# Optimization experiments

Hardware: AMD Instinct MI355X
Metric: run time of the kernel (lower is better)

The kernel has to match this reference:

```python
"""Hybrid decoder layer with parallel head groups (Hymba-style integration).

One trunk layer over all SEQ positions, causal throughout:
  x <- x + gate_a * RMSNorm_post( W_out [ headgroup_A(h) ; headgroup_B(h) ] ),  h = adaLN(RMSNorm_pre(x), c)
  x <- x + gate_f * RMSNorm_post( SwiGLU(adaLN(RMSNorm_pre(x), c)) )
  head group A: LongNet-style dilated sliding-window attention, (window, dilation) in
                {(128,1),(512,4),(2048,16)}, merged by softmax denominators
  head group B: differential attention (Diff-Transformer)

Inputs:  x (BATCH, SEQ, D_MODEL) f32, c (BATCH, D_MODEL) f32, positions (BATCH, SEQ) int32,
         plus per-layer parameters stacked along a leading DEPTH axis.
Output:  (BATCH, SEQ, D_MODEL)
"""
import math
import jax, jax.numpy as jnp
from jax import lax

D_MODEL = 2048
BATCH = 2
SEQ = 8192
DEPTH = 1

HEAD_DIM = 128
N_HEADS_TOTAL = D_MODEL // HEAD_DIM
N_HEADS_A = N_HEADS_TOTAL // 2
N_HEADS_B = N_HEADS_TOTAL - N_HEADS_A
DIFF_QK_DIM = HEAD_DIM // 2
WIDTH_A = N_HEADS_A * HEAD_DIM
WIDTH_B = N_HEADS_B * HEAD_DIM
MIX_WIDTH = WIDTH_A + WIDTH_B
IN_PROJ_WIDTH = 3 * WIDTH_A + 3 * WIDTH_B
DILATED_PATTERNS = ((128, 1), (512, 4), (2048, 16))
D_FF = -(-8 * D_MODEL // (3 * 256)) * 256
ROPE_THETA = 10000.0
RMS_EPS = 1e-6
Q_BLOCK = 128


def rmsnorm(x, g):
    xf = x.astype(jnp.float32)
    y = xf * lax.rsqrt(jnp.mean(xf * xf, axis=-1, keepdims=True) + RMS_EPS)
    return (y * g.astype(jnp.float32)).astype(x.dtype)


def rope(x, positions):
    """Rotary on the last axis (full dim). x: (B, S, ..., E), positions: (B, S)."""
    e = x.shape[-1]
    half = e // 2
    inv = ROPE_THETA ** (-jnp.arange(half, dtype=jnp.float32) / half)
    ang = positions.astype(jnp.float32)[..., None] * inv
    ang = ang.reshape(ang.shape[:2] + (1,) * (x.ndim - 3) + (half,))
    cos, sin = jnp.cos(ang), jnp.sin(ang)
    xf = x.astype(jnp.float32)
    x1, x2 = xf[..., :half], xf[..., half:]
    return jnp.concatenate([x1 * cos - x2 * sin, x2 * cos + x1 * sin], axis=-1).astype(x.dtype)


def dilated_window_attention(q, k, v, window, dilation):
    """Causal dilated window: query t attends t, t-d, t-2d, ..., t-window.
    Keys gathered by stride: positions with equal residue mod d form a subsequence
    on which the pattern is a contiguous band of n = window/d + 1 keys, handled by
    banded blocks of n queries against (previous block, current block).
    q, k, v: (B, S, H, E) (q pre-scaled). Returns out (B, S, H, E) f32, lse (B, S, H) f32."""
    B, S, H, E = q.shape
    n = window // dilation
    L = S // dilation
    nblk = -(-L // n)
    Lp = nblk * n

    def to_blocks(a):
        a = a.reshape(B, L, dilation, H, E)
        a = jnp.pad(a, ((0, 0), (0, Lp - L), (0, 0), (0, 0), (0, 0)))
        return a.reshape(B, nblk, n, dilation, H, E)

    def with_prev(a):
        prev = jnp.pad(a, ((0, 0), (1, 0), (0, 0), (0, 0), (0, 0), (0, 0)))[:, :-1]
        return jnp.concatenate([prev, a], axis=2)

    qb = to_blocks(q)
    kc = with_prev(to_blocks(k))
    vc = with_prev(to_blocks(v))

    s = jnp.einsum('bnqrhe,bnkrhe->bnrhqk', qb, kc).astype(jnp.float32)
    qi = jnp.arange(n)[:, None]
    kj = jnp.arange(2 * n)[None, :]
    dist = qi + n - kj
    band = (dist >= 0) & (dist <= n)
    blk = jnp.arange(nblk)[:, None, None]
    mask = band[None] & ((blk > 0) | (kj[None] >= n))
    s = jnp.where(mask[None, :, None, None], s, -jnp.inf)
    m = jnp.max(s, axis=-1, keepdims=True)
    p = jnp.exp(s - m)
    den = jnp.sum(p, axis=-1)
    o = jnp.einsum('bnrhqk,bnkrhe->bnqrhe', p, vc.astype(jnp.float32))
    o = o / den.transpose(0, 1, 4, 2, 3)[..., None]
    lse = (m[..., 0] + jnp.log(den)).transpose(0, 1, 4, 2, 3)
    o = o.reshape(B, Lp, dilation, H, E)[:, :L].reshape(B, S, H, E)
    lse = lse.reshape(B, Lp, dilation, H)[:, :L].reshape(B, S, H)
    return o, lse


def dilated_mixture_attention(q, k, v):
    """LongNet mixture of dilations: per-pattern outputs weighted by their softmax denominators."""
    outs, lses = [], []
    for window, dilation in DILATED_PATTERNS:
        o, lse = dilated_window_attention(q, k, v, window, dilation)
        outs.append(o)
        lses.append(lse)
    w = jax.nn.softmax(jnp.stack(lses, axis=0), axis=0)
    return jnp.sum(w[..., None] * jnp.stack(outs, axis=0), axis=0)


def differential_attention(q, k, v, lam):
    """Causal differential attention swept over 128-query blocks.
    q, k: (B, S, 2, H, e) (two maps, q pre-scaled), v: (B, S, H, E), lam: scalar."""
    B, S, _, H, e = q.shape
    n_q = S // Q_BLOCK
    q_blocks = q.reshape(B, n_q, Q_BLOCK, 2, H, e).transpose(1, 0, 2, 3, 4, 5)
    kpos = jnp.arange(S)
    vf = v.astype(jnp.float32)

    def one_block(args):
        bi, qblk = args
        s = jnp.einsum('bqmhe,bkmhe->bmhqk', qblk, k).astype(jnp.float32)
        qpos = bi * Q_BLOCK + jnp.arange(Q_BLOCK)
        causal = kpos[None, :] <= qpos[:, None]
        s = jnp.where(causal, s, -jnp.inf)
        a = jax.nn.softmax(s, axis=-1)
        attn = a[:, 0] - lam * a[:, 1]
        return jnp.einsum('bhqk,bkhe->bqhe', attn, vf)

    out = lax.map(one_block, (jnp.arange(n_q), q_blocks))
    return out.transpose(1, 0, 2, 3, 4).reshape(B, S, H, v.shape[-1])


def setup_inputs(seed: int = 0) -> dict:
    key = jax.random.key(seed)
    ks = jax.random.split(key, 20)
    f32 = jnp.float32

    def nrm(k, shape, scale):
        return jax.random.normal(k, shape, f32) * scale

    def gain(k):
        return 1.0 + nrm(k, (DEPTH, D_MODEL), 0.05)

    x = jax.random.normal(ks[0], (BATCH, SEQ, D_MODEL), f32)
    c = jax.random.normal(ks[1], (BATCH, D_MODEL), f32)
    offset = jax.random.randint(ks[2], (BATCH, 1), 0, 4096, dtype=jnp.int32)
    positions = offset + jnp.arange(SEQ, dtype=jnp.int32)[None, :]
    return {
        "x": x,
        "c": c,
        "positions": positions,
        "w_ada": nrm(ks[3], (DEPTH, D_MODEL, 6 * D_MODEL), 0.5 * D_MODEL ** -0.5),
        "b_ada": nrm(ks[4], (DEPTH, 6 * D_MODEL), 0.02),
        "g_pre_attn": gain(ks[5]),
        "w_in": nrm(ks[6], (DEPTH, D_MODEL, IN_PROJ_WIDTH), D_MODEL ** -0.5),
        "g_out_a": 1.0 + nrm(ks[7], (DEPTH, HEAD_DIM), 0.05),
        "lambda_q1": nrm(ks[8], (DEPTH, DIFF_QK_DIM), 0.1),
        "lambda_k1": nrm(ks[9], (DEPTH, DIFF_QK_DIM), 0.1),
        "lambda_q2": nrm(ks[10], (DEPTH, DIFF_QK_DIM), 0.1),
        "lambda_k2": nrm(ks[11], (DEPTH, DIFF_QK_DIM), 0.1),
        "g_subln_b": 1.0 + nrm(ks[12], (DEPTH, HEAD_DIM), 0.05),
        "w_out": nrm(ks[13], (DEPTH, MIX_WIDTH, D_MODEL), MIX_WIDTH ** -0.5),
        "g_post_attn": gain(ks[14]),
        "g_pre_ffn": gain(ks[15]),
        "w_gate": nrm(ks[16], (DEPTH, D_MODEL, D_FF), D_MODEL ** -0.5),
        "w_up": nrm(ks[17], (DEPTH, D_MODEL, D_FF), D_MODEL ** -0.5),
        "w_down": nrm(ks[18], (DEPTH, D_FF, D_MODEL), D_FF ** -0.5),
        "g_post_ffn": gain(ks[19]),
    }


def reference(x, c, positions, w_ada, b_ada, g_pre_attn, w_in, g_out_a,
              lambda_q1, lambda_k1, lambda_q2, lambda_k2, g_subln_b, w_out,
              g_post_attn, g_pre_ffn, w_gate, w_up, w_down, g_post_ffn):
    B, S, _ = x.shape
    scale_a = HEAD_DIM ** -0.5
    scale_b = DIFF_QK_DIM ** -0.5
    for l in range(DEPTH):
        lambda_init = 0.8 - 0.6 * math.exp(-0.3 * l)
        mod = jax.nn.silu(c) @ w_ada[l] + b_ada[l]
        sh_a, sc_a, gt_a, sh_f, sc_f, gt_f = [m[:, None, :] for m in jnp.split(mod, 6, axis=-1)]

        h = rmsnorm(x, g_pre_attn[l]) * (1.0 + sc_a) + sh_a
        proj = h @ w_in[l]
        qa, ka, va, qb, kb, vb = jnp.split(proj, 6, axis=-1)

        qa = rope(qa.reshape(B, S, N_HEADS_A, HEAD_DIM), positions) * scale_a
        ka = rope(ka.reshape(B, S, N_HEADS_A, HEAD_DIM), positions)
        va = va.reshape(B, S, N_HEADS_A, HEAD_DIM)
        oa = dilated_mixture_attention(qa, ka, va).astype(x.dtype)
        oa = rmsnorm(oa, g_out_a[l])

        qb = rope(qb.reshape(B, S, 2, N_HEADS_B, DIFF_QK_DIM), positions) * scale_b
        kb = rope(kb.reshape(B, S, 2, N_HEADS_B, DIFF_QK_DIM), positions)
        vb = vb.reshape(B, S, N_HEADS_B, HEAD_DIM)
        lam = (jnp.exp(jnp.sum(lambda_q1[l].astype(jnp.float32) * lambda_k1[l].astype(jnp.float32)))
               - jnp.exp(jnp.sum(lambda_q2[l].astype(jnp.float32) * lambda_k2[l].astype(jnp.float32)))
               + lambda_init)
        ob = differential_attention(qb, kb, vb, lam).astype(x.dtype)
        ob = rmsnorm(ob, g_subln_b[l]) * (1.0 - lambda_init)

        mix = jnp.concatenate([oa.reshape(B, S, WIDTH_A), ob.reshape(B, S, WIDTH_B)], axis=-1)
        x = x + gt_a * rmsnorm(mix @ w_out[l], g_post_attn[l])

        h = rmsnorm(x, g_pre_ffn[l]) * (1.0 + sc_f) + sh_f
        f = (jax.nn.silu(h @ w_gate[l]) * (h @ w_up[l])) @ w_down[l]
        x = x + gt_f * rmsnorm(f, g_post_ffn[l])
    return x
```

## Files before the change

kernel.hip:

```cpp
#include <hip/hip_runtime.h>
#include <hip/hip_bf16.h>
#include <hip/hip_cooperative_groups.h>
#include <cstdio>
#include <cstdint>
#include <cmath>
namespace pg8 {
#define PG8_LAS __attribute__((address_space(3)))
typedef unsigned short bf16_t;
typedef short bf16x8 __attribute__((ext_vector_type(8)));
typedef float f32x4 __attribute__((ext_vector_type(4)));
typedef unsigned u32x4 __attribute__((ext_vector_type(4)));
constexpr int BM = 256, BK = 64, HALF = 128, HTB = HALF * BK * 2  , STAGE_BYTES = 8 * HTB, NXCD = 8, WGM = 8;

__host__ __device__ __forceinline__ int lds_byte(int r, int c) { const int st = (r >> 4) * 2 + (c >> 5), rr = r & 15, cc = c & 31, ob = rr * 64 + cc * 2; return st * 1024 + (ob ^ (((ob >> 9) & 1) << 5)); }
__host__ __device__ __forceinline__ void stage_rc(int b, int& R, int& C) { const int st = b / 1024, sb = b % 1024, swz = sb ^ (((sb >> 9) & 1) << 5); R = (st >> 1) * 16 + swz / 64; C = (st & 1) * 32 + (swz % 64) / 2; }
__host__ __device__ __forceinline__ int perm32(int rho) { const int n = rho >> 4, i = rho & 15; return 8 * (i >> 2) + 4 * n + (i & 3); }

struct Unit { int pm, pn; };
struct Gemm { const bf16_t* A; const bf16_t* Bt; int M, N, K; };

struct StaticOrder {
    int nM, nN, nwg, G, c;
    __host__ __device__ void init(int M, int N, int G_, int c_) { nM = M / BM; nN = N / BM; nwg = nM * nN; G = G_; c = c_; }
    __host__ __device__ bool next(int i, Unit& u) const {
// ... 112 lines not shown
    bf16_t* O; int ldc;
    __device__ __forceinline__ void operator()(const f32x4 (&acc)[2][2][4][2], const Unit& u, int wr, int wc, int fr, int fq) const {
        const int col0 = u.pn * HALF + wc * 32 + 8 * fq, row0 = u.pm * BM + wr * 64 + fr;
#pragma unroll
        for (int ai = 0; ai < 2; ++ai)
#pragma unroll
            for (int m = 0; m < 4; ++m) { f32x4 r[2];
#pragma unroll
                for (int n = 0; n < 2; ++n) { const f32x4 g = acc[ai][0][m][n], up = acc[ai][1][m][n];
#pragma unroll
                    for (int i = 0; i < 4; ++i) { const float e = __builtin_amdgcn_exp2f(-1.4426950408889634f * g[i]); r[n][i] = g[i] * __builtin_amdgcn_rcpf(1.0f + e) * up[i]; } }
                *(u32x4*)(O + (size_t)(row0 + ai * HALF + m * 16) * ldc + col0) = pack8bf(r[0], r[1]); }
    }
};
template <class Epi, class Sched, bool ALIGN_EPI = false, bool SP2 = false>
__device__ __forceinline__ void gemm_phase(PG8_LAS unsigned char* lds, const Gemm g, const Sched& S, const Epi& E) {
    const int tid = threadIdx.x, wid = __builtin_amdgcn_readfirstlane(tid >> 6), lane = tid & 63, wr = wid >> 2, wc = wid & 3, fr = lane & 15, fq = lane >> 4;
    const int K = g.K, nt = K / BK;
    unsigned voffA[2], voffB[2];
#pragma unroll
    for (int i = 0; i < 2; ++i) { int R, C; stage_rc(tid * 16 + i * 8192, R, C); const int Rb = Epi::PERM ? ((R & ~31) + perm32(R & 31)) : R;
        voffA[i] = (unsigned)(R * K + C) * 2u; voffB[i] = (unsigned)(Rb * K + C) * 2u; }
    const size_t kstep = (size_t)(BK * 2);
    const size_t hstep = (size_t)HALF * K * 2;
    const size_t tstep = 2 * hstep;
    const unsigned ldsw = (unsigned)wid * 1024u;
    const int aoff = lds_byte(wr * 64 + fr, fq * 8), boff = lds_byte(wc * 32 + fr, fq * 8);
#define PG8_SA(b, h) (((b) * 2 + (h)) * HTB)
#define PG8_SB(b, h) ((4 + (b) * 2 + (h)) * HTB)
#define PG8_STAGE(bufoff, gbase, voff) do { _Pragma("unroll") for (int _i = 0; _i < 2; ++_i) \
        __builtin_amdgcn_global_load_lds((const unsigned*)((const char*)(gbase) + (voff)[_i]), (PG8_LAS unsigned*)(lds + (bufoff) + ldsw + _i * 8192), 16, 0, 0); } while (0)
#define PG8_LDA(dst, b, h) do { _Pragma("unroll") for (int m = 0; m < 4; ++m) _Pragma("unroll") for (int k = 0; k < 2; ++k) dst[m][k] = *(const PG8_LAS bf16x8*)(lds + PG8_SA(b, h) + aoff + m * 2048 + k * 1024); } while (0)
// ... 163 lines not shown
      asm volatile("ds_read_b64_tr_b16 %0,%1 offset:%c2":"=&v"(lo[ks]):"v"(vb),"i"(d0*4096+ks*1024):"memory");
      asm volatile("ds_read_b64_tr_b16 %0,%1 offset:%c2":"=&v"(hi[ks]):"v"(vb),"i"(d0*4096+ks*1024+512):"memory");}
    asm volatile("s_waitcnt lgkmcnt(0)":::"memory");SBAR();
    #define PK(k) (bf16x8){lo[k][0],lo[k][1],lo[k][2],lo[k][3],hi[k][0],hi[k][1],hi[k][2],hi[k][3]}
    o[d0]=__builtin_amdgcn_mfma_f32_32x32x16_bf16(pa0,PK(0),o[d0],0,0,0);
    o[d0]=__builtin_amdgcn_mfma_f32_32x32x16_bf16(pa1,PK(1),o[d0],0,0,0);
    o[d0]=__builtin_amdgcn_mfma_f32_32x32x16_bf16(pa2,PK(2),o[d0],0,0,0);
    o[d0]=__builtin_amdgcn_mfma_f32_32x32x16_bf16(pa3,PK(3),o[d0],0,0,0);
    #undef PK
  }
}

#ifndef ATTN_STORE16
#define ATTN_STORE16(p,v) (*(u32x4*)(p)=(v))
#endif
template<int THRL> __device__ __forceinline__ void attn_unit(int b,int h,int hv,int qb,const bf16*Q,const bf16*__restrict__ K,const bf16*__restrict__ V,bf16*O,char*shm){
  const int tid=threadIdx.x,lane=tid&63,r32=lane&31,hi=lane>>5; const int wid=__builtin_amdgcn_readfirstlane(tid>>6);
  const long rowbase=(long)b*SEQ; const int q0=qb*QB;
  const bf16*Qw=Q+(rowbase+q0+wid*QBLK)*DM+h*D;
  const bf16*Kh=K+rowbase*DM+h*D,*Vh=V+rowbase*DM+hv*D;
  const unsigned lds0=(unsigned)(uintptr_t)shm;
  float*wsf=(float*)(shm+LDS_WS)+wid*64;
  const bf16*ksrc=Kh+(long)lane*DM+wid*8;
  const bf16*vsrc=Vh+(long)(16*(wid&3)+(lane>>2))*DM+(wid>>2)*32+(lane&3)*8;
  const unsigned kdst=lds0+LDS_K+wid*1024, vdst=lds0+LDS_V+wid*1024;
  #define DMA_K(t,slot) glds16(ksrc+(long)(t)*KVBLK*DM,(unsigned)__builtin_amdgcn_readfirstlane(kdst+(slot)))
  #define DMA_V(t,slot) glds16(vsrc+(long)(t)*KVBLK*DM,(unsigned)__builtin_amdgcn_readfirstlane(vdst+(slot)))
  const int vb0=(int)(lds0+LDS_V)+((lane>>4)&1)*32+(lane&3)*8+(4*hi+((lane&15)>>2))*64;
  const char*Kbase=shm+LDS_K; bf16x8 kf[8];
  const lds_cptr shm3=(lds_cptr)shm; const lds_cptr kp0=shm3+LDS_K+hi*1024+r32*16; const lds_cptr vp0=shm3+LDS_V+((lane>>4)&1)*32+(lane&3)*8+(4*hi+((lane&15)>>2))*64;
  const int NT=(q0+QB)/KVBLK;
  DMA_K(0,0);DMA_V(0,0);DMA_K(1,SLOTB);
// ... 228 lines not shown
};
__device__ __forceinline__ int swa_jlo(int P0, int W) { const int lowk = P0 - W + 1; return lowk > 0 ? lowk / KVBLK : 0; }
#define ROW(p, k0, rr, RS) ((p) + ((unsigned)((k0) + (rr)) * (unsigned)(RS) + (unsigned)sc))
#define VMW() asm volatile("s_waitcnt vmcnt(0)" ::: "memory")
#define VMWN(n) asm volatile("s_waitcnt vmcnt(%0)" :: "i"(n) : "memory")
#define SLOAD_H(Kp, Vp, k0, RS) do { S.st_v0 = load8<TIn>(ROW(Vp, k0, sr, RS)); S.st_v1 = load8<TIn>(ROW(Vp, k0, 32 + sr, RS));              \
                         S.st_k0 = load8<TIn>(ROW(Kp, k0, sr, RS)); S.st_k1 = load8<TIn>(ROW(Kp, k0, 32 + sr, RS)); } while (0)
#define SWRITE_HK(bf) do { *(bf16x8*)(K_lds + (bf) * SHM_K + kws) = S.st_k0; *(bf16x8*)(K_lds + (bf) * SHM_K + kws + 32 * 256) = S.st_k1; } while (0)
#define SWRITE_HV(bf) do { *(bf16x8*)(V_lds + (bf) * SHM_V + vst0) = S.st_v0; *(bf16x8*)(V_lds + (bf) * SHM_V + vst1) = S.st_v1; } while (0)
#define SWRITE_H(bf) do { SWRITE_HV(bf); SWRITE_HK(bf); } while (0)
#define SLOAD_F(p, k0) do { S.sf0 = *(const f32x4*)ROW(p, k0, sr, D); S.sf1 = *(const f32x4*)(ROW(p, k0, sr, D) + 4);                \
                            S.sf2 = *(const f32x4*)ROW(p, k0, 32 + sr, D); S.sf3 = *(const f32x4*)(ROW(p, k0, 32 + sr, D) + 4); } while (0)
#define SWRITE_KF(bf) do { *(bf16x8*)(K_lds + (bf) * SHM_K + kws) = pack8(S.sf0, S.sf1); *(bf16x8*)(K_lds + (bf) * SHM_K + kws + 32 * 256) = pack8(S.sf2, S.sf3); } while (0)
#define SWRITE_VF(bf) do { *(bf16x8*)(V_lds + (bf) * SHM_V + vst0) = pack8(S.sf0, S.sf1); *(bf16x8*)(V_lds + (bf) * SHM_V + vst1) = pack8(S.sf2, S.sf3); } while (0)
template <class TIn, class TOut>
__device__ __forceinline__ void causal_swa_prime(const BlockRef<TIn, TOut>& cur, int W, char* lds, Seam<TIn>& S) {
    constexpr bool F32 = same_t<TIn, float>::v;
    const int tid = threadIdx.x, wid = __builtin_amdgcn_readfirstlane(tid >> 6), lane = tid & 63, r32 = lane & 31, hi = lane >> 5;
    const int sr = tid >> 4, sc = (tid & 15) * 8, kws = KSWZ(sr, sc * 2); char* K_lds = lds + 2 * SHM_V;
    const int kb0 = swa_jlo(cur.P0, W) * KVBLK;
    for (int d0 = 0; d0 < 8; ++d0) S.qr[d0] = load8<TIn>(cur.Q + (unsigned)(wid * QBLK + r32) * (unsigned)cur.rs + d0 * 16 + hi * 8);
    if constexpr (F32) { SLOAD_F((const float*)cur.K, kb0); VMW(); SWRITE_KF(0); SBAR(); SLOAD_F((const float*)cur.V, kb0); }
    else { SLOAD_H(cur.K, cur.V, kb0, cur.rs); VMW(); SWRITE_HK(0); }
    __syncthreads();
}
template <class TIn, class TOut>
__device__ __forceinline__ void causal_swa_block(const BlockRef<TIn, TOut>& cur, const BlockRef<TIn, TOut>& nxt, int skv, int W, char* lds, Seam<TIn>& S) {
    constexpr bool F32 = same_t<TIn, float>::v;
    const int tid = threadIdx.x, wid = __builtin_amdgcn_readfirstlane(tid >> 6), lane = tid & 63, r32 = lane & 31, hi = lane >> 5;
    const int j_lo = swa_jlo(cur.P0, W);
    int j_hi = (cur.P0 + QB - 1) / KVBLK + 1; if (j_hi > skv / KVBLK) j_hi = skv / KVBLK;
    const int NT = j_hi - j_lo;
    const int kbn = swa_jlo(nxt.P0, W) * KVBLK;
    const int qlo = cur.P0 + wid * QBLK, qm = qlo + r32 - 4 * hi;
    char* V_lds = lds; char* K_lds = lds + 2 * SHM_V;
    float* ws = (float*)(lds + 2 * SHM_V + 2 * SHM_K) + wid * 64; float* li_l = ws, * al_l = ws + 32;
    float m_reg = -1e30f, l_reg = 0; f32x16 o[4] = {};
    const int sr = tid >> 4, sc = (tid & 15) * 8, vst0 = v_st(sr, sc), vst1 = v_st(32 + sr, sc), kws = KSWZ(sr, sc * 2);
    const int vb0 = (int)(uintptr_t)V_lds + v_rd_base(lane);
    const TIn* Kh = cur.K; const TIn* Vh = cur.V;
#define RESC(a) do { if (__any((a) < 1.f)) { if (hi == 0) al_l[r32] = (a); asm volatile("s_waitcnt lgkmcnt(0)" ::: "memory");              \
                     for (int d_ = 0; d_ < 4; ++d_) for (int r = 0; r < 16; ++r) o[d_][r] *= al_l[crow(r, hi)]; } } while (0)
#define KBASE(t) ((j_lo + (t)) * KVBLK)
#define ACT(t) (KBASE(t) <= qlo + QBLK - 1 && KBASE(t) + KVBLK - 1 >= qlo - W + 1)
// ... 65 lines not shown
#undef MASKT
#undef SEAM_K0
#undef HALF_STEP
}
#undef ROW
#undef VMW
#undef VMWN
#undef SLOAD_H
#undef SWRITE_HK
#undef SWRITE_HV
#undef SWRITE_H
#undef SLOAD_F
#undef SWRITE_KF
#undef SWRITE_VF
}
namespace cg = cooperative_groups;
constexpr int NWAVES = 8;
constexpr int BATCH = 2, SEQ = 8192, DM = 2048, T = BATCH * SEQ, NIN = 6144, DFF = 5632, NGU = 2 * DFF, NMOD = 6 * DM;
constexpr float RMS_EPS = 1e-6f;
constexpr size_t MiB = 1u << 20;
constexpr size_t WS_MOD = 1 * MiB, WS_SSQ = 2 * MiB, WS_LSE = 4 * MiB, WS_CSA = 6 * MiB, WS_CSB = 14 * MiB;
constexpr size_t WS_WIN = 18 * MiB, WS_WOUT = 42 * MiB, WS_WGU = 50 * MiB, WS_WDN = 94 * MiB;
constexpr size_t WS_H = 116 * MiB, WS_OB0 = 116 * MiB, WS_OB1 = 148 * MiB, WS_H2 = 116 * MiB;
constexpr size_t WS_R = 180 * MiB;
constexpr size_t WS_QA = WS_R, WS_KA = WS_R + 32 * MiB, WS_VA = WS_R + 64 * MiB, WS_QB = WS_R + 96 * MiB, WS_KB = WS_R + 128 * MiB, WS_VB = WS_R + 160 * MiB;
constexpr size_t WS_OA = WS_R + 192 * MiB;
constexpr size_t WS_MIX = WS_R, WS_Y = WS_R + 64 * MiB, WS_ACT = WS_R, WS_F = WS_R + 176 * MiB, WS_END = WS_R + 304 * MiB;
constexpr int LDS_BYTES = 147456;

typedef unsigned short bf16;
// ... 59 lines not shown
        v4u o; o.x = pk2(s[0 * 33], s[1 * 33]); o.y = pk2(s[2 * 33], s[3 * 33]); o.z = pk2(s[4 * 33], s[5 * 33]); o.w = pk2(s[6 * 33], s[7 * 33]);
        *(v4u*)(WT + (size_t)(dst_row0 + n) * K + k0 + 8 * c) = o; }
    LDS_WAIT(); asm volatile("" ::: "memory");
}
__device__ __forceinline__ int win_dst_row(int n0) {
    const int pn = n0 >> 8, loc = n0 & 255, kind = pn >> 2; int nl = loc;
    if (kind == 0 || kind == 1) nl = 128 * ((loc >> 6) & 1) + 64 * (loc >> 7) + (loc & 63);
    else if (kind == 3 || kind == 4) nl = 128 * ((loc >> 5) & 1) + 32 * (loc >> 6) + (loc & 31);
    return pn * 256 + nl;
}

#define AIN(i) ((const float*)kargs_[(i)])
#define PHASE_PTRS() \
    typedef const void* __attribute__((address_space(4))) const kargp_t; kargp_t* kargs_ = (kargp_t*)__builtin_amdgcn_kernarg_segment_ptr(); asm volatile("" : "+s"(kargs_)); \
    unsigned char* ws = (unsigned char*)kargs_[21]; \
    int tid = threadIdx.x; asm volatile("" : "+v"(tid)); const int lane = tid & 63, wave = __builtin_amdgcn_readfirstlane(tid >> 6); \
    const int G = gridDim.x, bx = blockIdx.x; const int vcu = (bx % 8) * (G / 8) + bx / 8; \
    const int gw = bx * NWAVES + wave, NGW = G * NWAVES; (void)vcu; (void)gw; (void)NGW; (void)lane; \
    const float* x = AIN(I_X); \
    float* MOD = (float*)(ws + WS_MOD); float* SSQ = (float*)(ws + WS_SSQ); float* LSE = (float*)(ws + WS_LSE); \
    float* CSA = (float*)(ws + WS_CSA); float* CSB = (float*)(ws + WS_CSB); \
    bf16* WIN = (bf16*)(ws + WS_WIN); bf16* WOUT = (bf16*)(ws + WS_WOUT); bf16* WGU = (bf16*)(ws + WS_WGU); bf16* WDN = (bf16*)(ws + WS_WDN); \
    bf16* HB = (bf16*)(ws + WS_H); bf16* H2 = (bf16*)(ws + WS_H2); bf16* OB0 = (bf16*)(ws + WS_OB0); bf16* OB1 = (bf16*)(ws + WS_OB1); \
    bf16* QA = (bf16*)(ws + WS_QA); bf16* KA = (bf16*)(ws + WS_KA); bf16* VA = (bf16*)(ws + WS_VA); \
    bf16* QB = (bf16*)(ws + WS_QB); bf16* KB = (bf16*)(ws + WS_KB); bf16* VB = (bf16*)(ws + WS_VB); \
    bf16* OA = (bf16*)(ws + WS_OA); bf16* MIX = (bf16*)(ws + WS_MIX); float* Y = (float*)(ws + WS_Y); bf16* ACT = (bf16*)(ws + WS_ACT); float* F = (float*)(ws + WS_F); \
    (void)0
struct DiffUnit { int b, hq, hv, qb, m; };
struct DiffSched { int vcu;
  __device__ __forceinline__ bool next(int i, DiffUnit& u) const { if (i >= 8) return false; const int s = vcu & 15, bh = vcu >> 4; u.b = bh >> 3; const int h = bh & 7; u.m = (i >> 1) & 1; u.hq = u.m * 8 + h; u.hv = 2 * h + (i & 1); u.qb = (i & 4) ? 31 - s : s; return true; } };
#define RUNS(lo, hi, k) ((k) >= (lo) && (k) <= (hi))
#define RUN(k) (MODE == 0 || (MODE == 1 && RUNS(0, 2, k)) || (MODE == 2 && (k) == 3) || (MODE == 3 && (k) == 4) || (MODE == 4 && RUNS(5, 10, k)))
#define SYNC(k) (MODE == 0 || (MODE == 1 && (k) < 2) || (MODE == 4 && (k) >= 5))
template <int MODE> __global__ void __launch_bounds__(NWAVES * 64, 2) fwd_megakernel(Args args) {
    extern __shared__ __attribute__((aligned(16))) unsigned char lds[];
    if constexpr (RUN(0)) {
        PHASE_PTRS();
        const bool split = G >= 96; const int nada = 48;
        if (!split || bx < nada) {
            for (int chunk = bx; chunk < nada; chunk += (split ? nada : G)) {
                LAS float* sil = (LAS float*)lds; LAS float* red = (LAS float*)(lds + 16384);
                const float* cv = AIN(I_C);
                for (int i = tid; i < 2 * DM; i += NWAVES * 64) { const float c = cv[i]; sil[i] = c / (1.0f + __expf(-c)); }
                __syncthreads();
                const float* wa = AIN(I_WADA) + chunk * 256 + 4 * lane;
                f32x4 a0 = {0.f, 0.f, 0.f, 0.f}, a1 = {0.f, 0.f, 0.f, 0.f};
                const int kbeg = wave * 256;
#pragma unroll 1
                for (int k = kbeg; k < kbeg + 256; k += 8) {
                    f32x4 w[8];
// ... 23 lines not shown
                int r = it;
                if (r < I_IN) { const int nb = NIN / 32, kb = r / nb, n0 = (r % nb) * 32; transpose_item(AIN(I_WIN), DM, NIN, WIN, win_dst_row(n0), kb * 64, n0, scr, lane); continue; } r -= I_IN;
                if (r < I_OUT) { const int nb = DM / 32, kb = r / nb, n0 = (r % nb) * 32; transpose_item(AIN(I_WOUT), DM, DM, WOUT, n0, kb * 64, n0, scr, lane); continue; } r -= I_OUT;
                if (r < I_G) { const int nb = DFF / 32, kb = r / nb, n0 = (r % nb) * 32; transpose_item(AIN(I_WGATE), DM, DFF, WGU, (n0 >> 7) * 256 + (n0 & 127), kb * 64, n0, scr, lane); continue; } r -= I_G;
                if (r < I_G) { const int nb = DFF / 32, kb = r / nb, n0 = (r % nb) * 32; transpose_item(AIN(I_WUP), DM, DFF, WGU, (n0 >> 7) * 256 + 128 + (n0 & 127), kb * 64, n0, scr, lane); continue; } r -= I_G;
                { const int nb = DM / 32, kb = r / nb, n0 = (r % nb) * 32; transpose_item(AIN(I_WDOWN), DFF, DM, WDN, n0, kb * 64, n0, scr, lane); }
            }
            const int* pos = (const int*)AIN(I_POS);
            const int ct = cb * (NWAVES * 64) + tid, NCT = CG * NWAVES * 64;
#pragma unroll 1
            for (int i = ct; i < T * 96; i += NCT) {
                if (i < T * 64) { const int t = i >> 6, e = i & 63; float co, si; sincos_d((double)pos[t] * INV_FREQ[e], co, si); *(float2*)(CSA + (size_t)i * 2) = make_float2(co, si); }
                else { const int i2 = i - T * 64, t = i2 >> 5, e = i2 & 31; float co, si; sincos_d((double)pos[t] * INV_FREQ[2 * e], co, si); *(float2*)(CSB + (size_t)i2 * 2) = make_float2(co, si); }
            }
        }
    }
    if constexpr (SYNC(0)) cg::this_grid().sync();

    if constexpr (RUN(1)) {
        PHASE_PTRS();
        const float* g = AIN(I_GPREA);
#pragma unroll 1
        for (int m = gw; m < T; m += NGW) {
            const int b = m >> 13; const float* xr = x + (size_t)m * DM + 4 * lane; const float* sh = MOD + b * NMOD + 4 * lane; const float* sc = sh + DM;
            f32x4 v[8]; float ss = 0.f;
#pragma unroll
            for (int j = 0; j < 8; ++j) { v[j] = *(const f32x4*)(xr + 256 * j); ss += (v[j][0] * v[j][0] + v[j][1] * v[j][1]) + (v[j][2] * v[j][2] + v[j][3] * v[j][3]); }
            const float rstd = 1.0f / sqrtf(wave_sum(ss) * (1.0f / DM) + RMS_EPS);
            bf16* hr = HB + (size_t)m * DM + 4 * lane;
#pragma unroll
            for (int j = 0; j < 8; ++j) { const f32x4 gg = *(const f32x4*)(g + 4 * lane + 256 * j), s1 = *(const f32x4*)(sc + 256 * j), s0 = *(const f32x4*)(sh + 256 * j);
                const f32x4 o = (v[j] * rstd) * gg * (s1 + 1.0f) + s0; v2u w; w.x = pk2(o[0], o[1]); w.y = pk2(o[2], o[3]); *(v2u*)(hr + 256 * j) = w; }
        }
    }
    if constexpr (SYNC(1)) cg::this_grid().sync();

    if constexpr (RUN(2)) {
        PHASE_PTRS();
        pg8::Gemm gm{HB, WIN, T, NIN, DM}; pg8::StaticOrder S; S.init(T, NIN, G, bx);
        pg8::EpiInProj E{ws, attn_body::C2};
        static_assert(WS_CSA == pg8::EpiInProj::O_CSA && WS_CSB == pg8::EpiInProj::O_CSB && WS_QA == pg8::EpiInProj::O_QA && WS_KA == pg8::EpiInProj::O_KA && WS_VA == pg8::EpiInProj::O_VA && WS_QB == pg8::EpiInProj::O_QB && WS_KB == pg8::EpiInProj::O_KB && WS_VB == pg8::EpiInProj::O_VB, "workspace map");
        pg8::gemm_phase<pg8::EpiInProj, pg8::StaticOrder, true, true>((PG8_LAS unsigned char*)lds, gm, S, E);
    }
    if constexpr (SYNC(2)) cg::this_grid().sync();

    if constexpr (RUN(3) || RUN(4)) {
        PHASE_PTRS();
        using BR = swa::BlockRef<swa::bf16, swa::bf16>;
        constexpr int NIT = 16 * 96;
        auto mk = [](int id, bf16* QA_, bf16* KA_, bf16* VA_, bf16* OA_, float* LSE_) -> BR {
            const int bh = id / 96, rem = id % 96, p = rem >> 5, blk = rem & 31, sh2 = 2 * p, d = 1 << sh2, nblk = 32 >> sh2, r = blk / nblk, qb = blk % nblk;
            BR br; const size_t base = ((size_t)bh * SEQ + r) * 128, qoff = (size_t)qb * 256 * d * 128;
            br.Q = (const swa::bf16*)(QA_ + base + qoff); br.K = (const swa::bf16*)(KA_ + base); br.V = (const swa::bf16*)(VA_ + base);
            br.O = (swa::bf16*)(OA_ + (size_t)p * ((size_t)T * 1024) + base + qoff);
            br.LSE = LSE_ + (size_t)p * (16 * SEQ) + (size_t)bh * SEQ + r + (size_t)qb * 256 * d;
            br.P0 = qb * 256; br.rs = 128 * d; br.ls = d; return br;
        };
        if constexpr (RUN(3)) {
        int id = bx;
        if (id < NIT) {
            BR cur = mk(id, QA, KA, VA, OA, LSE);
            swa::Seam<swa::bf16> Sm;
            swa::causal_swa_prime<swa::bf16, swa::bf16>(cur, 129, (char*)lds, Sm);
#pragma unroll 1
            for (;;) {
                const bool last = id + G >= NIT;
                const BR nxt = last ? cur : mk(id + G, QA, KA, VA, OA, LSE);
                swa::causal_swa_block<swa::bf16, swa::bf16>(cur, nxt, SEQ, 129, (char*)lds, Sm);
                if (last) break;
                cur = nxt; id += G;
            }
        }
        }
        __syncthreads();
        if constexpr (RUN(4))
        { DiffSched S; S.vcu = vcu; DiffUnit u;
          for (int i = 0; S.next(i, u); ++i) attn_body::attn_unit<8>(u.b, u.hq, u.hv, u.qb, (const attn_body::bf16*)QB, (const attn_body::bf16*)KB, (const attn_body::bf16*)VB, (attn_body::bf16*)(u.m ? OB1 : OB0), (char*)lds); }
    }
    if constexpr (SYNC(4)) cg::this_grid().sync();

    if constexpr (RUN(5)) {
        PHASE_PTRS();
        const float lam = __expf(wave_sum(AIN(I_LQ1)[lane] * AIN(I_LK1)[lane])) - __expf(wave_sum(AIN(I_LQ2)[lane] * AIN(I_LK2)[lane])) + 0.2f;
        const int hl = lane >> 4, c = lane & 15;
        f32x4 ga0 = *(const f32x4*)(AIN(I_GOUTA) + c * 8), ga1 = *(const f32x4*)(AIN(I_GOUTA) + c * 8 + 4);
        f32x4 gb0 = *(const f32x4*)(AIN(I_GSUB) + c * 8) * 0.8f, gb1 = *(const f32x4*)(AIN(I_GSUB) + c * 8 + 4) * 0.8f;
#pragma unroll 1
        for (int t = gw; t < T; t += NGW) {
            const int b = t >> 13, s = t & 8191;
#pragma unroll
            for (int st = 0; st < 2; ++st) {
                const int head = 4 * st + hl; const size_t ro = (size_t)(b * 8 + head) * SEQ + s;
                const float l0 = LSE[ro], l1 = LSE[16 * SEQ + ro], l2 = LSE[32 * SEQ + ro];
                const float mx = fmaxf(l0, fmaxf(l1, l2)); float w0 = __expf(l0 - mx), w1 = __expf(l1 - mx), w2 = __expf(l2 - mx); const float inv = 1.0f / (w0 + w1 + w2); w0 *= inv; w1 *= inv; w2 *= inv;
// ... 11 lines not shown
#pragma unroll
            for (int st = 0; st < 2; ++st) {
                const int head = 4 * st + hl; const size_t off = (size_t)t * 1024 + head * 128 + c * 8;
                const v4u a = *(const v4u*)(OB0 + off), bq = *(const v4u*)(OB1 + off);
                float o[8];
#pragma unroll
                for (int i = 0; i < 4; ++i) { o[2 * i] = bflo(a[i]) - lam * bflo(bq[i]); o[2 * i + 1] = bfhi(a[i]) - lam * bfhi(bq[i]); }
                float ss = 0.f;
#pragma unroll
                for (int i = 0; i < 8; ++i) ss += o[i] * o[i];
                const float rstd = 1.0f / sqrtf(sum16(ss) * (1.0f / 128.0f) + RMS_EPS);
                v4u w; w.x = pk2(o[0] * rstd * gb0[0], o[1] * rstd * gb0[1]); w.y = pk2(o[2] * rstd * gb0[2], o[3] * rstd * gb0[3]); w.z = pk2(o[4] * rstd * gb1[0], o[5] * rstd * gb1[1]); w.w = pk2(o[6] * rstd * gb1[2], o[7] * rstd * gb1[3]);
                *(v4u*)(MIX + (size_t)t * DM + 1024 + head * 128 + c * 8) = w;
            }
        }
    }
    if constexpr (SYNC(5)) cg::this_grid().sync();

    if constexpr (RUN(6)) {
        PHASE_PTRS();
        pg8::Gemm gm{MIX, WOUT, T, DM, DM}; pg8::StaticOrder S; S.init(T, DM, G, bx);
        pg8::EpiF32Ssq E{Y, DM, SSQ};
        pg8::gemm_phase<pg8::EpiF32Ssq, pg8::StaticOrder, true, true>((PG8_LAS unsigned char*)lds, gm, S, E);
    }
    if constexpr (SYNC(6)) cg::this_grid().sync();

    if constexpr (RUN(7)) {
        PHASE_PTRS();
        const float* gpa = AIN(I_GPOSTA); const float* gpf = AIN(I_GPREF);
#pragma unroll 1
        for (int m = gw; m < T; m += NGW) {
            const int b = m >> 13; const float* mod = MOD + b * NMOD + 4 * lane;
            const float sq = wave_sum(lane < 32 ? SSQ[(size_t)m * 32 + lane] : 0.f);
            const float rstdy = 1.0f / sqrtf(sq * (1.0f / DM) + RMS_EPS);
            const float* yr = Y + (size_t)m * DM + 4 * lane; const float* xr = x + (size_t)m * DM + 4 * lane; float* x1r = ((float*)kargs_[20]) + (size_t)m * DM + 4 * lane;
            f32x4 v[8]; float ss = 0.f;
#pragma unroll
            for (int j = 0; j < 8; ++j) { const f32x4 yy = *(const f32x4*)(yr + 256 * j), xx = *(const f32x4*)(xr + 256 * j), gt = *(const f32x4*)(mod + 2 * DM + 256 * j), gp = *(const f32x4*)(gpa + 4 * lane + 256 * j);
                v[j] = xx + gt * ((yy * rstdy) * gp); *(f32x4*)(x1r + 256 * j) = v[j]; ss += (v[j][0] * v[j][0] + v[j][1] * v[j][1]) + (v[j][2] * v[j][2] + v[j][3] * v[j][3]); }
            const float rstd = 1.0f / sqrtf(wave_sum(ss) * (1.0f / DM) + RMS_EPS);
            bf16* hr = H2 + (size_t)m * DM + 4 * lane;
#pragma unroll
            for (int j = 0; j < 8; ++j) { const f32x4 gg = *(const f32x4*)(gpf + 4 * lane + 256 * j), s0 = *(const f32x4*)(mod + 3 * DM + 256 * j), s1 = *(const f32x4*)(mod + 4 * DM + 256 * j);
                const f32x4 o = (v[j] * rstd) * gg * (s1 + 1.0f) + s0; v2u w; w.x = pk2(o[0], o[1]); w.y = pk2(o[2], o[3]); *(v2u*)(hr + 256 * j) = w; }
        }
    }
    if constexpr (SYNC(7)) cg::this_grid().sync();

    if constexpr (RUN(8)) {
        PHASE_PTRS();
        pg8::Gemm gm{H2, WGU, T, NGU, DM}; pg8::StaticOrder S; S.init(T, NGU, G, bx);
        pg8::EpiSwiGLU E{ACT, DFF};
        pg8::gemm_phase<pg8::EpiSwiGLU, pg8::StaticOrder, true, true>((PG8_LAS unsigned char*)lds, gm, S, E);
    }
    if constexpr (SYNC(8)) cg::this_grid().sync();

    if constexpr (RUN(9)) {
        PHASE_PTRS();
        pg8::Gemm gm{ACT, WDN, T, DM, DFF}; pg8::StaticOrder S; S.init(T, DM, G, bx);
        pg8::EpiF32Ssq E{F, DM, SSQ};
        pg8::gemm_phase<pg8::EpiF32Ssq, pg8::StaticOrder, true, true>((PG8_LAS unsigned char*)lds, gm, S, E);
    }
    if constexpr (SYNC(9)) cg::this_grid().sync();

    if constexpr (RUN(10)) {
        PHASE_PTRS();
        const float* gpf = AIN(I_GPOSTF);
#pragma unroll 1
        for (int m = gw; m < T; m += NGW) {
            const int b = m >> 13; const float* mod = MOD + b * NMOD + 5 * DM + 4 * lane;
            const float sq = wave_sum(lane < 32 ? SSQ[(size_t)m * 32 + lane] : 0.f);
            const float rstdf = 1.0f / sqrtf(sq * (1.0f / DM) + RMS_EPS);
            const float* fr = F + (size_t)m * DM + 4 * lane; float* orow = ((float*)kargs_[20]) + (size_t)m * DM + 4 * lane;
#pragma unroll
            for (int j = 0; j < 8; ++j) { const f32x4 ff = *(const f32x4*)(fr + 256 * j), xx = *(const f32x4*)(orow + 256 * j), gt = *(const f32x4*)(mod + 256 * j), gp = *(const f32x4*)(gpf + 4 * lane + 256 * j);
                *(f32x4*)(orow + 256 * j) = xx + gt * ((ff * rstdf) * gp); }
        }
    }
// ... 35 lines not shown
```

Before: 2.531 ms.

## Replace cooperative grid syncs with hierarchical per-XCD atomic barrier

```diff
diff --git a/kernel.hip b/kernel.hip
--- a/kernel.hip
+++ b/kernel.hip
@@ -1,3 +1,6 @@
+#ifndef MK_MULTI_LAUNCH
+#define MK_ONE_LAUNCH 1
+#endif
 #include <hip/hip_runtime.h>
 #include <hip/hip_bf16.h>
 #include <hip/hip_cooperative_groups.h>
@@ -150,8 +153,8 @@
     }
 };
 template <class Epi, class Sched, bool ALIGN_EPI = false, bool SP2 = false>
-__device__ __forceinline__ void gemm_phase(PG8_LAS unsigned char* lds, const Gemm g, const Sched& S, const Epi& E) {
-    const int tid = threadIdx.x, wid = __builtin_amdgcn_readfirstlane(tid >> 6), lane = tid & 63, wr = wid >> 2, wc = wid & 3, fr = lane & 15, fq = lane >> 4;
+__device__ __forceinline__ void gemm_phase(PG8_LAS unsigned char* lds, const Gemm g, const Sched& S, const Epi& E, const int tid_in) {
+    const int tid = tid_in, wid = __builtin_amdgcn_readfirstlane(tid >> 6), lane = tid & 63, wr = wid >> 2, wc = wid & 3, fr = lane & 15, fq = lane >> 4;
     const int K = g.K, nt = K / BK;
     unsigned voffA[2], voffB[2];
 #pragma unroll
@@ -345,8 +348,8 @@
 #ifndef ATTN_STORE16
 #define ATTN_STORE16(p,v) (*(u32x4*)(p)=(v))
 #endif
-template<int THRL> __device__ __forceinline__ void attn_unit(int b,int h,int hv,int qb,const bf16*Q,const bf16*__restrict__ K,const bf16*__restrict__ V,bf16*O,char*shm){
-  const int tid=threadIdx.x,lane=tid&63,r32=lane&31,hi=lane>>5; const int wid=__builtin_amdgcn_readfirstlane(tid>>6);
+template<int THRL> __device__ __forceinline__ void attn_unit(int b,int h,int hv,int qb,const bf16*Q,const bf16*__restrict__ K,const bf16*__restrict__ V,bf16*O,char*shm,const int tid_in){
+  const int tid=tid_in,lane=tid&63,r32=lane&31,hi=lane>>5; const int wid=__builtin_amdgcn_readfirstlane(tid>>6);
   const long rowbase=(long)b*SEQ; const int q0=qb*QB;
   const bf16*Qw=Q+(rowbase+q0+wid*QBLK)*DM+h*D;
   const bf16*Kh=K+rowbase*DM+h*D,*Vh=V+rowbase*DM+hv*D;
@@ -605,9 +608,9 @@
 #define SWRITE_KF(bf) do { *(bf16x8*)(K_lds + (bf) * SHM_K + kws) = pack8(S.sf0, S.sf1); *(bf16x8*)(K_lds + (bf) * SHM_K + kws + 32 * 256) = pack8(S.sf2, S.sf3); } while (0)
 #define SWRITE_VF(bf) do { *(bf16x8*)(V_lds + (bf) * SHM_V + vst0) = pack8(S.sf0, S.sf1); *(bf16x8*)(V_lds + (bf) * SHM_V + vst1) = pack8(S.sf2, S.sf3); } while (0)
 template <class TIn, class TOut>
-__device__ __forceinline__ void causal_swa_prime(const BlockRef<TIn, TOut>& cur, int W, char* lds, Seam<TIn>& S) {
+__device__ __forceinline__ void causal_swa_prime(const BlockRef<TIn, TOut>& cur, int W, char* lds, Seam<TIn>& S, const int tid_in) {
     constexpr bool F32 = same_t<TIn, float>::v;
-    const int tid = threadIdx.x, wid = __builtin_amdgcn_readfirstlane(tid >> 6), lane = tid & 63, r32 = lane & 31, hi = lane >> 5;
+    const int tid = tid_in, wid = __builtin_amdgcn_readfirstlane(tid >> 6), lane = tid & 63, r32 = lane & 31, hi = lane >> 5;
     const int sr = tid >> 4, sc = (tid & 15) * 8, kws = KSWZ(sr, sc * 2); char* K_lds = lds + 2 * SHM_V;
     const int kb0 = swa_jlo(cur.P0, W) * KVBLK;
     for (int d0 = 0; d0 < 8; ++d0) S.qr[d0] = load8<TIn>(cur.Q + (unsigned)(wid * QBLK + r32) * (unsigned)cur.rs + d0 * 16 + hi * 8);
@@ -616,9 +619,9 @@
     __syncthreads();
 }
 template <class TIn, class TOut>
-__device__ __forceinline__ void causal_swa_block(const BlockRef<TIn, TOut>& cur, const BlockRef<TIn, TOut>& nxt, int skv, int W, char* lds, Seam<TIn>& S) {
+__device__ __forceinline__ void causal_swa_block(const BlockRef<TIn, TOut>& cur, const BlockRef<TIn, TOut>& nxt, int skv, int W, char* lds, Seam<TIn>& S, const int tid_in) {
     constexpr bool F32 = same_t<TIn, float>::v;
-    const int tid = threadIdx.x, wid = __builtin_amdgcn_readfirstlane(tid >> 6), lane = tid & 63, r32 = lane & 31, hi = lane >> 5;
+    const int tid = tid_in, wid = __builtin_amdgcn_readfirstlane(tid >> 6), lane = tid & 63, r32 = lane & 31, hi = lane >> 5;
     const int j_lo = swa_jlo(cur.P0, W);
     int j_hi = (cur.P0 + QB - 1) / KVBLK + 1; if (j_hi > skv / KVBLK) j_hi = skv / KVBLK;
     const int NT = j_hi - j_lo;
@@ -714,6 +717,76 @@
 #undef SWRITE_KF
 #undef SWRITE_VF
 }
+#define LAS __attribute__((address_space(3)))
+#define RLX_AGENT __ATOMIC_RELAXED, __HIP_MEMORY_SCOPE_AGENT
+#define XB_TMO      128
+#define XB_XCNT(j)  (256  + 64 * (j))
+#define XB_XSUB(j)  (1280 + 64 * (j))
+#define XB_XGEN(j)  (2304 + 64 * (j))
+#define XB_TOP      3328
+#define XB_TOPGEN   3392
+#define XCD_BAR_WORDS 3456
+#define XB_SPIN_CAP (1u << 18)
+
+__device__ __forceinline__ unsigned xb_ld(unsigned* p)              { return __hip_atomic_load(p, __ATOMIC_RELAXED, __HIP_MEMORY_SCOPE_AGENT); }
+__device__ __forceinline__ unsigned xb_add(unsigned* p, unsigned v) { return __hip_atomic_fetch_add(p, v, __ATOMIC_RELAXED, __HIP_MEMORY_SCOPE_AGENT); }
+__device__ __forceinline__ unsigned xb_xcc_id() { return (unsigned)__builtin_amdgcn_s_getreg((3 << 11) | 20) & 0xFu; }
+#define XB_SPIN(cond, bar) do { unsigned _sp = 0; while (cond) { __builtin_amdgcn_s_sleep(1); \
+    if ((++_sp & 255u) == 0u) { if (xb_ld(&(bar)[XB_TMO])) break; if (_sp > XB_SPIN_CAP) { atomicAdd(&(bar)[XB_TMO], 1u); break; } } } } while (0)
+
+struct XcdBarrier {
+    unsigned* bar; unsigned x;
+    volatile LAS unsigned* st;
+};
+
+__device__ __forceinline__ XcdBarrier xcd_barrier_post(unsigned* bar, volatile LAS unsigned* st, const int tid) {
+    XcdBarrier b; b.bar = bar; b.x = xb_xcc_id(); b.st = st;
+    if (tid == 0) (void)xb_add(&bar[XB_XCNT(b.x)], 1u);
+    return b;
+}
+__device__ __forceinline__ void xcd_barrier_complete(unsigned* bar, unsigned x, unsigned& nloc, unsigned& nx) {
+    const unsigned G = gridDim.x * gridDim.y * gridDim.z;
+    unsigned sum, cnt, mine, sp = 0u;
+    for (;;) {
+        sum = 0u; cnt = 0u; mine = 0u;
+#pragma unroll
+        for (unsigned j = 0; j < 16; ++j) { const unsigned c = xb_ld(&bar[XB_XCNT(j)]); sum += c; cnt += (c > 0u) ? 1u : 0u; mine = (j == x) ? c : mine; }
+        if (sum == G) break;
+        __builtin_amdgcn_s_sleep(1);
+        if ((++sp & 255u) == 0u) { if (xb_ld(&bar[XB_TMO])) break; if (sp > XB_SPIN_CAP) { atomicAdd(&bar[XB_TMO], 1u); break; } }
+    }
+    nloc = mine > 0u ? mine : 1u; nx = cnt > 0u ? cnt : 1u;
+}
+
+__device__ __forceinline__ void xcd_barrier(const XcdBarrier& b, const int tid) {
+    asm volatile("s_waitcnt vmcnt(0)" ::: "memory");
+    __syncthreads();
+    if (tid == 0) {
+        unsigned* bar = b.bar;
+        __builtin_amdgcn_s_waitcnt(0);
+        unsigned nloc = b.st[0], nx = b.st[1];
+        if (nloc == 0u) { xcd_barrier_complete(bar, b.x, nloc, nx); b.st[0] = nloc; b.st[1] = nx; }
+        const unsigned old = xb_add(&bar[XB_XSUB(b.x)], 1u);
+        const unsigned gen = old / nloc;
+        if (old + 1u == (gen + 1u) * nloc) {
+            __builtin_amdgcn_fence(__ATOMIC_RELEASE, "agent");
+            asm volatile("s_waitcnt vmcnt(0)" ::: "memory");
+            const unsigned og = xb_add(&bar[XB_TOP], 1u);
+            const unsigned tg = og / nx;
+            if (og + 1u == (tg + 1u) * nx) xb_add(&bar[XB_TOPGEN], 1u);
+            else XB_SPIN(xb_ld(&bar[XB_TOPGEN]) == tg, bar);
+            __builtin_amdgcn_fence(__ATOMIC_ACQUIRE, "agent");
+            xb_add(&bar[XB_XGEN(b.x)], 1u);
+            asm volatile("s_waitcnt vmcnt(0)" ::: "memory");
+        } else {
+            XB_SPIN(xb_ld(&bar[XB_XGEN(b.x)]) == gen, bar);
+            __builtin_amdgcn_fence(__ATOMIC_ACQUIRE, "agent");
+            asm volatile("s_waitcnt vmcnt(0)" ::: "memory");
+        }
+    }
+    __syncthreads();
+}
+
 namespace cg = cooperative_groups;
 constexpr int NWAVES = 8;
 constexpr int BATCH = 2, SEQ = 8192, DM = 2048, T = BATCH * SEQ, NIN = 6144, DFF = 5632, NGU = 2 * DFF, NMOD = 6 * DM;
@@ -803,7 +876,7 @@
 #define PHASE_PTRS() \
     typedef const void* __attribute__((address_space(4))) const kargp_t; kargp_t* kargs_ = (kargp_t*)__builtin_amdgcn_kernarg_segment_ptr(); asm volatile("" : "+s"(kargs_)); \
     unsigned char* ws = (unsigned char*)kargs_[21]; \
-    int tid = threadIdx.x; asm volatile("" : "+v"(tid)); const int lane = tid & 63, wave = __builtin_amdgcn_readfirstlane(tid >> 6); \
+    int lz_ = 0; asm volatile("" : "+v"(lz_)); const int lane = (int)__builtin_amdgcn_mbcnt_hi(~0u, __builtin_amdgcn_mbcnt_lo(~0u, (unsigned)lz_)); const int wave = wave_s, tid = wave_s * 64 + lane; \
     const int G = gridDim.x, bx = blockIdx.x; const int vcu = (bx % 8) * (G / 8) + bx / 8; \
     const int gw = bx * NWAVES + wave, NGW = G * NWAVES; (void)vcu; (void)gw; (void)NGW; (void)lane; \
     const float* x = AIN(I_X); \
@@ -821,8 +894,24 @@
 #define RUNS(lo, hi, k) ((k) >= (lo) && (k) <= (hi))
 #define RUN(k) (MODE == 0 || (MODE == 1 && RUNS(0, 2, k)) || (MODE == 2 && (k) == 3) || (MODE == 3 && (k) == 4) || (MODE == 4 && RUNS(5, 10, k)))
 #define SYNC(k) (MODE == 0 || (MODE == 1 && (k) < 2) || (MODE == 4 && (k) >= 5))
+constexpr int LDS_BARST = LDS_BYTES - 64;
+#define GRID_BAR() do { int lzb_ = 0; asm volatile("" : "+v"(lzb_)); const int lane_b = (int)__builtin_amdgcn_mbcnt_hi(~0u, __builtin_amdgcn_mbcnt_lo(~0u, (unsigned)lzb_)); typedef const void* __attribute__((address_space(4))) const kargq_t; kargq_t* kq_ = (kargq_t*)__builtin_amdgcn_kernarg_segment_ptr(); asm volatile("" : "+s"(kq_)); \
+    XcdBarrier b_; b_.bar = (unsigned*)kq_[21]; b_.x = xb_xcc_id(); b_.st = (volatile LAS unsigned*)((LAS unsigned char*)lds + LDS_BARST); xcd_barrier(b_, wave_s * 64 + lane_b); } while (0)
 template <int MODE> __global__ void __launch_bounds__(NWAVES * 64, 2) fwd_megakernel(Args args) {
     extern __shared__ __attribute__((aligned(16))) unsigned char lds[];
+    int wave_s;
+    {
+        const int tid0 = threadIdx.x;
+        wave_s = __builtin_amdgcn_readfirstlane(tid0 >> 6); asm volatile("" : "+s"(wave_s));
+        if constexpr (MODE == 0 || MODE == 1 || MODE == 4) {
+            unsigned* barw = (unsigned*)args.ws;
+            if (blockIdx.x == 0) for (int i = tid0; i < XCD_BAR_WORDS; i += NWAVES * 64) __hip_atomic_store(barw + i, 0u, __ATOMIC_RELAXED, __HIP_MEMORY_SCOPE_AGENT);
+            if (tid0 < 2) ((volatile LAS unsigned*)((LAS unsigned char*)lds + LDS_BARST))[tid0] = 0u;
+            __threadfence();
+            cooperative_groups::this_grid().sync();
+            (void)xcd_barrier_post(barw, (volatile LAS unsigned*)((LAS unsigned char*)lds + LDS_BARST), tid0);
+        }
+    }
     if constexpr (RUN(0)) {
         PHASE_PTRS();
         const bool split = G >= 96; const int nada = 48;
@@ -876,8 +965,8 @@
                 else { const int i2 = i - T * 64, t = i2 >> 5, e = i2 & 31; float co, si; sincos_d((double)pos[t] * INV_FREQ[2 * e], co, si); *(float2*)(CSB + (size_t)i2 * 2) = make_float2(co, si); }
             }
         }
-    }
-    if constexpr (SYNC(0)) cg::this_grid().sync();
+        if constexpr (SYNC(0)) GRID_BAR();
+    }
 
     if constexpr (RUN(1)) {
         PHASE_PTRS();
@@ -894,17 +983,17 @@
             for (int j = 0; j < 8; ++j) { const f32x4 gg = *(const f32x4*)(g + 4 * lane + 256 * j), s1 = *(const f32x4*)(sc + 256 * j), s0 = *(const f32x4*)(sh + 256 * j);
                 const f32x4 o = (v[j] * rstd) * gg * (s1 + 1.0f) + s0; v2u w; w.x = pk2(o[0], o[1]); w.y = pk2(o[2], o[3]); *(v2u*)(hr + 256 * j) = w; }
         }
-    }
-    if constexpr (SYNC(1)) cg::this_grid().sync();
+        if constexpr (SYNC(1)) GRID_BAR();
+    }
 
     if constexpr (RUN(2)) {
         PHASE_PTRS();
         pg8::Gemm gm{HB, WIN, T, NIN, DM}; pg8::StaticOrder S; S.init(T, NIN, G, bx);
         pg8::EpiInProj E{ws, attn_body::C2};
         static_assert(WS_CSA == pg8::EpiInProj::O_CSA && WS_CSB == pg8::EpiInProj::O_CSB && WS_QA == pg8::EpiInProj::O_QA && WS_KA == pg8::EpiInProj::O_KA && WS_VA == pg8::EpiInProj::O_VA && WS_QB == pg8::EpiInProj::O_QB && WS_KB == pg8::EpiInProj::O_KB && WS_VB == pg8::EpiInProj::O_VB, "workspace map");
-        pg8::gemm_phase<pg8::EpiInProj, pg8::StaticOrder, true, true>((PG8_LAS unsigned char*)lds, gm, S, E);
-    }
-    if constexpr (SYNC(2)) cg::this_grid().sync();
+        pg8::gemm_phase<pg8::EpiInProj, pg8::StaticOrder, true, true>((PG8_LAS unsigned char*)lds, gm, S, E, tid);
+        if constexpr (SYNC(2)) GRID_BAR();
+    }
 
     if constexpr (RUN(3) || RUN(4)) {
         PHASE_PTRS();
@@ -923,12 +1012,12 @@
         if (id < NIT) {
             BR cur = mk(id, QA, KA, VA, OA, LSE);
             swa::Seam<swa::bf16> Sm;
-            swa::causal_swa_prime<swa::bf16, swa::bf16>(cur, 129, (char*)lds, Sm);
+            swa::causal_swa_prime<swa::bf16, swa::bf16>(cur, 129, (char*)lds, Sm, tid);
 #pragma unroll 1
             for (;;) {
                 const bool last = id + G >= NIT;
                 const BR nxt = last ? cur : mk(id + G, QA, KA, VA, OA, LSE);
-                swa::causal_swa_block<swa::bf16, swa::bf16>(cur, nxt, SEQ, 129, (char*)lds, Sm);
+                swa::causal_swa_block<swa::bf16, swa::bf16>(cur, nxt, SEQ, 129, (char*)lds, Sm, tid);
                 if (last) break;
                 cur = nxt; id += G;
             }
@@ -936,10 +1025,11 @@
         }
         __syncthreads();
         if constexpr (RUN(4))
-        { DiffSched S; S.vcu = vcu; DiffUnit u;
-          for (int i = 0; S.next(i, u); ++i) attn_body::attn_unit<8>(u.b, u.hq, u.hv, u.qb, (const attn_body::bf16*)QB, (const attn_body::bf16*)KB, (const attn_body::bf16*)VB, (attn_body::bf16*)(u.m ? OB1 : OB0), (char*)lds); }
-    }
-    if constexpr (SYNC(4)) cg::this_grid().sync();
+        { int lz2_ = 0; asm volatile("" : "+v"(lz2_)); const int lane2 = (int)__builtin_amdgcn_mbcnt_hi(~0u, __builtin_amdgcn_mbcnt_lo(~0u, (unsigned)lz2_)); const int tid2 = wave_s * 64 + lane2;
+          DiffSched S; S.vcu = (int)((blockIdx.x % 8) * (gridDim.x / 8) + blockIdx.x / 8); DiffUnit u;
+          for (int i = 0; S.next(i, u); ++i) attn_body::attn_unit<8>(u.b, u.hq, u.hv, u.qb, (const attn_body::bf16*)QB, (const attn_body::bf16*)KB, (const attn_body::bf16*)VB, (attn_body::bf16*)(u.m ? OB1 : OB0), (char*)lds, tid2); }
+        if constexpr (SYNC(4)) GRID_BAR();
+    }
 
     if constexpr (RUN(5)) {
         PHASE_PTRS();
@@ -981,16 +1071,16 @@
                 *(v4u*)(MIX + (size_t)t * DM + 1024 + head * 128 + c * 8) = w;
             }
         }
-    }
-    if constexpr (SYNC(5)) cg::this_grid().sync();
+        if constexpr (SYNC(5)) GRID_BAR();
+    }
 
     if constexpr (RUN(6)) {
         PHASE_PTRS();
         pg8::Gemm gm{MIX, WOUT, T, DM, DM}; pg8::StaticOrder S; S.init(T, DM, G, bx);
         pg8::EpiF32Ssq E{Y, DM, SSQ};
-        pg8::gemm_phase<pg8::EpiF32Ssq, pg8::StaticOrder, true, true>((PG8_LAS unsigned char*)lds, gm, S, E);
-    }
-    if constexpr (SYNC(6)) cg::this_grid().sync();
+        pg8::gemm_phase<pg8::EpiF32Ssq, pg8::StaticOrder, true, true>((PG8_LAS unsigned char*)lds, gm, S, E, tid);
+        if constexpr (SYNC(6)) GRID_BAR();
+    }
 
     if constexpr (RUN(7)) {
         PHASE_PTRS();
@@ -1011,24 +1101,24 @@
             for (int j = 0; j < 8; ++j) { const f32x4 gg = *(const f32x4*)(gpf + 4 * lane + 256 * j), s0 = *(const f32x4*)(mod + 3 * DM + 256 * j), s1 = *(const f32x4*)(mod + 4 * DM + 256 * j);
                 const f32x4 o = (v[j] * rstd) * gg * (s1 + 1.0f) + s0; v2u w; w.x = pk2(o[0], o[1]); w.y = pk2(o[2], o[3]); *(v2u*)(hr + 256 * j) = w; }
         }
-    }
-    if constexpr (SYNC(7)) cg::this_grid().sync();
+        if constexpr (SYNC(7)) GRID_BAR();
+    }
 
     if constexpr (RUN(8)) {
         PHASE_PTRS();
         pg8::Gemm gm{H2, WGU, T, NGU, DM}; pg8::StaticOrder S; S.init(T, NGU, G, bx);
         pg8::EpiSwiGLU E{ACT, DFF};
-        pg8::gemm_phase<pg8::EpiSwiGLU, pg8::StaticOrder, true, true>((PG8_LAS unsigned char*)lds, gm, S, E);
-    }
-    if constexpr (SYNC(8)) cg::this_grid().sync();
+        pg8::gemm_phase<pg8::EpiSwiGLU, pg8::StaticOrder, true, true>((PG8_LAS unsigned char*)lds, gm, S, E, tid);
+        if constexpr (SYNC(8)) GRID_BAR();
+    }
 
     if constexpr (RUN(9)) {
         PHASE_PTRS();
         pg8::Gemm gm{ACT, WDN, T, DM, DFF}; pg8::StaticOrder S; S.init(T, DM, G, bx);
         pg8::EpiF32Ssq E{F, DM, SSQ};
-        pg8::gemm_phase<pg8::EpiF32Ssq, pg8::StaticOrder, true, true>((PG8_LAS unsigned char*)lds, gm, S, E);
-    }
-    if constexpr (SYNC(9)) cg::this_grid().sync();
+        pg8::gemm_phase<pg8::EpiF32Ssq, pg8::StaticOrder, true, true>((PG8_LAS unsigned char*)lds, gm, S, E, tid);
+        if constexpr (SYNC(9)) GRID_BAR();
+    }
 
     if constexpr (RUN(10)) {
         PHASE_PTRS();
```

After: 2.392 ms. 5.5% less time.
